# Optimization experiments

Hardware: AMD Instinct MI355X
Metric: run time of the kernel (lower is better)

The kernel has to match this reference:

```python
"""Hybrid conditioned decoder block: parallel short-gated-convolution and multi-scale causal pooling mixers
merged by per-channel sigmoid gates (Griffin-style), followed by a SwiGLU FFN, with adaLN-style
shift/scale/gate conditioning from a per-sequence vector c on every sub-layer, and a final RMSNorm.

Inputs:  x (BATCH, SEQ, D_MODEL) float32, c (BATCH, D_MODEL) float32, plus per-layer weights
         (stacked along a leading DEPTH axis).
Output:  (BATCH, SEQ, D_MODEL).
"""
import jax, jax.numpy as jnp
from jax import lax

D_MODEL = 4096
BATCH = 1
SEQ = 8192
DEPTH = 1

CONV_WIDTH = D_MODEL // 2
CONV_K = 3
POOL_WINDOWS = (2, 4, 8, 16)
N_POOL_GROUPS = len(POOL_WINDOWS)
POOL_WIDTH = D_MODEL // 2
POOL_GROUP = POOL_WIDTH // N_POOL_GROUPS
N_BRANCHES = 2
FFN_HIDDEN = ((8 * D_MODEL // 3 + 255) // 256) * 256
N_MOD = 6
IN_COLS = 3 * CONV_WIDTH + POOL_WIDTH + N_BRANCHES * D_MODEL
EPS = 1e-6


def rms_norm(x, gain):
    x32 = x.astype(jnp.float32)
    y = x32 * lax.rsqrt(jnp.mean(x32 * x32, axis=-1, keepdims=True) + EPS)
    return (y * gain.astype(jnp.float32)).astype(x.dtype)


def modulate(h, shift, scale):
    return h * (1.0 + scale[:, None, :]) + shift[:, None, :]


def causal_short_conv(u, w):
    s = u.shape[1]
    k_width = w.shape[0]
    up = jnp.pad(u, ((0, 0), (k_width - 1, 0), (0, 0)))
    y = w[0] * up[:, 0:s]
    for k in range(1, k_width):
        y = y + w[k] * up[:, k:k + s]
    return y


def causal_mean_minus_self(u, window):
    b, s, ch = u.shape
    u32 = u.astype(jnp.float32)
    cs = jnp.concatenate([jnp.zeros((b, 1, ch), jnp.float32), jnp.cumsum(u32, axis=1)], axis=1)
    hi = cs[:, 1:]
    lo = jnp.pad(cs[:, :s + 1 - window], ((0, 0), (window - 1, 0), (0, 0)))
    count = jnp.minimum(jnp.arange(1, s + 1), window).astype(jnp.float32)[None, :, None]
    return ((hi - lo) / count - u32).astype(u.dtype)


def hybrid_mixer(h, w_in, b_branch_gate, conv_w, w_conv_out, w_pool_group, pool_scale, w_pool_out, w_o):
    b, s, _ = h.shape
    proj = jnp.einsum('bsd,dn->bsn', h, w_in)
    c0 = CONV_WIDTH
    splits = [c0, 2 * c0, 3 * c0, 3 * c0 + POOL_WIDTH, 3 * c0 + POOL_WIDTH + D_MODEL]
    gate_b, gate_c, v, p, g_conv, g_pool = jnp.split(proj, splits, axis=-1)

    y_conv = jnp.einsum('bsc,cd->bsd', gate_b * causal_short_conv(gate_c * v, conv_w), w_conv_out)

    pg = p.reshape(b, s, N_POOL_GROUPS, POOL_GROUP)
    pooled = jnp.stack([causal_mean_minus_self(pg[:, :, g], POOL_WINDOWS[g]) for g in range(N_POOL_GROUPS)], axis=2)
    mixed = jnp.einsum('bsgc,gce->bsge', pooled, w_pool_group).reshape(b, s, POOL_WIDTH) * pool_scale
    y_pool = jnp.einsum('bsc,cd->bsd', mixed, w_pool_out)

    gb_conv, gb_pool = jnp.split(b_branch_gate, 2)
    merged = jax.nn.sigmoid(g_conv + gb_conv) * y_conv + jax.nn.sigmoid(g_pool + gb_pool) * y_pool
    return jnp.einsum('bsd,de->bse', merged, w_o)


def swiglu_ffn(h, w_gate_up, w_down):
    gu = jnp.einsum('bsd,df->bsf', h, w_gate_up)
    g, u = jnp.split(gu, 2, axis=-1)
    return jnp.einsum('bsf,fd->bsd', jax.nn.silu(g) * u, w_down)


def setup_inputs(seed: int = 0) -> dict:
    key = jax.random.key(seed)
    ks = jax.random.split(key, 20)
    f32 = jnp.float32
    nrm = lambda k, shape, scale: jax.random.normal(k, shape, f32) * scale
    return {
        "x": nrm(ks[0], (BATCH, SEQ, D_MODEL), 1.0),
        "c": nrm(ks[1], (BATCH, D_MODEL), 1.0),
        "w_ada": nrm(ks[2], (DEPTH, D_MODEL, N_MOD * D_MODEL), D_MODEL ** -0.5),
        "b_ada": nrm(ks[3], (DEPTH, N_MOD * D_MODEL), 0.02),
        "norm1_gain": 1.0 + nrm(ks[4], (DEPTH, D_MODEL), 0.05),
        "w_in": nrm(ks[5], (DEPTH, D_MODEL, IN_COLS), D_MODEL ** -0.5),
        "b_branch_gate": nrm(ks[6], (DEPTH, N_BRANCHES * D_MODEL), 0.02),
        "conv_w": nrm(ks[7], (DEPTH, CONV_K, CONV_WIDTH), CONV_K ** -0.5),
        "w_conv_out": nrm(ks[8], (DEPTH, CONV_WIDTH, D_MODEL), CONV_WIDTH ** -0.5),
        "w_pool_group": nrm(ks[9], (DEPTH, N_POOL_GROUPS, POOL_GROUP, POOL_GROUP), POOL_GROUP ** -0.5),
        "pool_scale": 1.0 + nrm(ks[10], (DEPTH, POOL_WIDTH), 0.05),
        "w_pool_out": nrm(ks[11], (DEPTH, POOL_WIDTH, D_MODEL), POOL_WIDTH ** -0.5),
        "w_o": nrm(ks[12], (DEPTH, D_MODEL, D_MODEL), D_MODEL ** -0.5),
        "norm2_gain": 1.0 + nrm(ks[13], (DEPTH, D_MODEL), 0.05),
        "w_gate_up": nrm(ks[14], (DEPTH, D_MODEL, 2 * FFN_HIDDEN), D_MODEL ** -0.5),
        "w_down": nrm(ks[15], (DEPTH, FFN_HIDDEN, D_MODEL), FFN_HIDDEN ** -0.5),
        "final_norm_gain": 1.0 + nrm(ks[16], (D_MODEL,), 0.05),
    }


def reference(x, c, w_ada, b_ada, norm1_gain, w_in, b_branch_gate, conv_w, w_conv_out, w_pool_group,
              pool_scale, w_pool_out, w_o, norm2_gain, w_gate_up, w_down, final_norm_gain):
    cs = jax.nn.silu(c)
    for l in range(DEPTH):
        mod = jnp.einsum('bd,dm->bm', cs, w_ada[l]) + b_ada[l]
        shift1, scale1, gate1, shift2, scale2, gate2 = jnp.split(mod, N_MOD, axis=-1)

        h = modulate(rms_norm(x, norm1_gain[l]), shift1, scale1)
        y = hybrid_mixer(h, w_in[l], b_branch_gate[l], conv_w[l], w_conv_out[l], w_pool_group[l],
                         pool_scale[l], w_pool_out[l], w_o[l])
        x = x + gate1[:, None, :] * y

        h = modulate(rms_norm(x, norm2_gain[l]), shift2, scale2)
        x = x + gate2[:, None, :] * swiglu_ffn(h, w_gate_up[l], w_down[l])
    return rms_norm(x, final_norm_gain)
```

## Files before the change

kernel.hip:

```cpp
#include <hip/hip_runtime.h>
#include <cstdio>
#include <cstdint>

#ifndef MK_N_LAUNCHES
#define MK_N_LAUNCHES 1
#endif

namespace pg8 {
#define PG8_LAS __attribute__((address_space(3)))
typedef unsigned short bf16_t;
typedef short bf16x8 __attribute__((ext_vector_type(8)));
typedef float f32x4 __attribute__((ext_vector_type(4)));
typedef unsigned u32x4 __attribute__((ext_vector_type(4)));
constexpr int BM = 256, BK = 64, HALF = 128, HTB = HALF * BK * 2  , STAGE_BYTES = 8 * HTB, NXCD = 8, WGM = 8;

__host__ __device__ __forceinline__ int lds_byte(int r, int c) { const int st = (r >> 4) * 2 + (c >> 5), rr = r & 15, cc = c & 31, ob = rr * 64 + cc * 2; return st * 1024 + (ob ^ (((ob >> 9) & 1) << 5)); }
__host__ __device__ __forceinline__ void stage_rc(int b, int& R, int& C) { const int st = b / 1024, sb = b % 1024, swz = sb ^ (((sb >> 9) & 1) << 5); R = (st >> 1) * 16 + swz / 64; C = (st & 1) * 32 + (swz % 64) / 2; }
__host__ __device__ __forceinline__ int perm32(int rho) { const int n = rho >> 4, i = rho & 15; return 8 * (i >> 2) + 4 * n + (i & 3); }

struct Unit { int pm, pn, half; const char* a; const char* b; };
struct Gemm { int K, lda, ldb; };

template <int MODE> struct Order {
    int nM, nN, nwg, G, c; const char* A; const char* B; size_t a_tile, b_tile;
    __device__ __forceinline__ void init(int M, int N, int G_, int c_, const void* A_, const void* B_, int lda, int ldb) { nM = M / BM; nN = N / BM; nwg = nM * nN; G = G_; c = c_; A = (const char*)A_; B = (const char*)B_; a_tile = (size_t)BM * lda * 2; b_tile = (size_t)BM * ldb * 2; }
    __device__ __forceinline__ bool next(int i, Unit& u) const {
        const int ti = (MODE == 2) ? (i >> 1) : i;
        const long L = (long)ti * G + c; if (L >= nwg) return false;
        int wgid = (int)L; { const int q = nwg / NXCD, r = nwg % NXCD, xcd = wgid % NXCD, off = wgid / NXCD; wgid = (xcd < r ? xcd * (q + 1) : r * (q + 1) + (xcd - r) * q) + off; }
        const int nig = WGM * nN, gid = wgid / nig, fm = gid * WGM, gsz = (nM - fm) < WGM ? (nM - fm) : WGM;
        u.pm = fm + ((wgid % nig) % gsz); u.pn = (wgid % nig) / gsz; u.half = (MODE == 2) ? (i & 1) : 0;
        u.a = A + (size_t)u.pm * a_tile + (MODE == 1 ? (size_t)(u.pn >> 1) * 1024 : 0) + (MODE == 2 ? (size_t)u.half * 4096 : 0);
        u.b = B + (size_t)u.pn * b_tile + (MODE == 2 ? (size_t)u.half * 4096 : 0);
        return true;
    }
};

__device__ __forceinline__ unsigned cvt_pk_bf16(float lo, float hi) { unsigned r; asm volatile("v_cvt_pk_bf16_f32 %0, %1, %2" : "=v"(r) : "v"(lo), "v"(hi)); return r; }
__device__ __forceinline__ float bf_lo(unsigned w) { return __uint_as_float(w << 16); }
__device__ __forceinline__ float bf_hi(unsigned w) { return __uint_as_float(w & 0xffff0000u); }
__device__ __forceinline__ float exp_neg(float x) { return __builtin_amdgcn_exp2f(x * -1.44269504089f); }

struct EpiBf16 {
    static constexpr bool PERM = true;
    bf16_t* O; int ldc; const float* scale;
    __device__ __forceinline__ bool keep(const Unit&) const { return false; }
    __device__ __forceinline__ void operator()(f32x4 (&acc)[2][2][4][2], const Unit& u, int wr, int wc, int fr, int fq) const {
        const int row0 = u.pm * BM + wr * 64 + fr, col0 = u.pn * BM + wc * 32 + 8 * fq;
        f32x4 sv[2][2];
#pragma unroll
        for (int bj = 0; bj < 2; ++bj)
#pragma unroll
            for (int n = 0; n < 2; ++n) sv[bj][n] = scale ? *(const f32x4*)(scale + col0 + bj * HALF + 4 * n) : (f32x4){1.f, 1.f, 1.f, 1.f};
#pragma unroll
        for (int ai = 0; ai < 2; ++ai)
#pragma unroll
            for (int m = 0; m < 4; ++m) { bf16_t* rowp = O + (size_t)(row0 + ai * HALF + m * 16) * ldc + col0;
#pragma unroll
                for (int bj = 0; bj < 2; ++bj) { const f32x4 v0 = acc[ai][bj][m][0] * sv[bj][0], v1 = acc[ai][bj][m][1] * sv[bj][1];
                    u32x4 w; w.x = cvt_pk_bf16(v0[0], v0[1]); w.y = cvt_pk_bf16(v0[2], v0[3]); w.z = cvt_pk_bf16(v1[0], v1[1]); w.w = cvt_pk_bf16(v1[2], v1[3]);
                    *(u32x4*)(rowp + bj * HALF) = w; } }
    }
};
struct EpiMerge {
    static constexpr bool PERM = true;
    const bf16_t* proj; const float* gbias; bf16_t* O;
    __device__ __forceinline__ bool keep(const Unit& u) const { return u.half == 0; }
    __device__ __forceinline__ void operator()(f32x4 (&acc)[2][2][4][2], const Unit& u, int wr, int wc, int fr, int fq) const {
        const int row0 = u.pm * BM + wr * 64 + fr, col0 = u.pn * BM + wc * 32 + 8 * fq;
#pragma unroll
        for (int bj = 0; bj < 2; ++bj) {
            const int col = col0 + bj * HALF;
            const f32x4 bp0 = *(const f32x4*)(gbias + 4096 + col), bp1 = *(const f32x4*)(gbias + 4096 + col + 4);
            if (u.half == 0) {
                const f32x4 bc0 = *(const f32x4*)(gbias + col), bc1 = *(const f32x4*)(gbias + col + 4);
#pragma unroll
                for (int ai = 0; ai < 2; ++ai)
#pragma unroll
                    for (int m = 0; m < 4; ++m) { const bf16_t* rp = proj + (size_t)(row0 + ai * HALF + m * 16) * 16384 + col;
                        const u32x4 gc = *(const u32x4*)(rp + 8192), gp = *(const u32x4*)(rp + 12288);
#pragma unroll
                        for (int e = 0; e < 4; ++e) {
                            const float a0 = fmaxf(bf_lo(gc[e]) + (e < 2 ? bc0[2 * e] : bc1[2 * e - 4]), -60.f), a1 = fmaxf(bf_hi(gc[e]) + (e < 2 ? bc0[2 * e + 1] : bc1[2 * e - 3]), -60.f);
                            const float b0 = fmaxf(bf_lo(gp[e]) + (e < 2 ? bp0[2 * e] : bp1[2 * e - 4]), -60.f), b1 = fmaxf(bf_hi(gp[e]) + (e < 2 ? bp0[2 * e + 1] : bp1[2 * e - 3]), -60.f);
                            const float r0 = (1.f + exp_neg(b0)) * __builtin_amdgcn_rcpf(1.f + exp_neg(a0)), r1 = (1.f + exp_neg(b1)) * __builtin_amdgcn_rcpf(1.f + exp_neg(a1));
                            if (e < 2) { acc[ai][bj][m][0][2 * e] *= r0; acc[ai][bj][m][0][2 * e + 1] *= r1; } else { acc[ai][bj][m][1][2 * e - 4] *= r0; acc[ai][bj][m][1][2 * e - 3] *= r1; } } }
            } else {
#pragma unroll
                for (int ai = 0; ai < 2; ++ai)
#pragma unroll
                    for (int m = 0; m < 4; ++m) { const size_t row = (size_t)(row0 + ai * HALF + m * 16);
                        const u32x4 gp = *(const u32x4*)(proj + row * 16384 + 12288 + col); float s[8];
#pragma unroll
                        for (int e = 0; e < 4; ++e) {
                            const float b0 = fmaxf(bf_lo(gp[e]) + (e < 2 ? bp0[2 * e] : bp1[2 * e - 4]), -60.f), b1 = fmaxf(bf_hi(gp[e]) + (e < 2 ? bp0[2 * e + 1] : bp1[2 * e - 3]), -60.f);
                            s[2 * e] = __builtin_amdgcn_rcpf(1.f + exp_neg(b0)); s[2 * e + 1] = __builtin_amdgcn_rcpf(1.f + exp_neg(b1)); }
                        const f32x4 v0 = acc[ai][bj][m][0], v1 = acc[ai][bj][m][1];
                        u32x4 w; w.x = cvt_pk_bf16(v0[0] * s[0], v0[1] * s[1]); w.y = cvt_pk_bf16(v0[2] * s[2], v0[3] * s[3]); w.z = cvt_pk_bf16(v1[0] * s[4], v1[1] * s[5]); w.w = cvt_pk_bf16(v1[2] * s[6], v1[3] * s[7]);
                        *(u32x4*)(O + row * 4096 + col) = w; }
            }
        }
    }
};
struct EpiResid {
    static constexpr bool PERM = false;
    const float* base; const float* gate; float* out; int ldc;
    __device__ __forceinline__ bool keep(const Unit&) const { return false; }
    __device__ __forceinline__ void operator()(f32x4 (&acc)[2][2][4][2], const Unit& u, int wr, int wc, int fr, int fq) const {
        const int row0 = u.pm * BM + wr * 64 + fr, col0 = u.pn * BM + wc * 32 + 4 * fq;
        f32x4 gv[2][2];
#pragma unroll
        for (int bj = 0; bj < 2; ++bj)
#pragma unroll
            for (int n = 0; n < 2; ++n) gv[bj][n] = *(const f32x4*)(gate + col0 + bj * HALF + n * 16);
#pragma unroll
        for (int ai = 0; ai < 2; ++ai)
#pragma unroll
            for (int m = 0; m < 4; ++m) { const size_t off = (size_t)(row0 + ai * HALF + m * 16) * ldc + col0;
#pragma unroll
                for (int bj = 0; bj < 2; ++bj)
#pragma unroll
                    for (int n = 0; n < 2; ++n) { const f32x4 bs = *(const f32x4*)(base + off + bj * HALF + n * 16); *(f32x4*)(out + off + bj * HALF + n * 16) = bs + gv[bj][n] * acc[ai][bj][m][n]; }
                if (m & 1) asm volatile("" ::: "memory"); }
    }
};
struct EpiSwiglu {
    static constexpr bool PERM = true;
    bf16_t* O; int ldc;
    __device__ __forceinline__ bool keep(const Unit&) const { return false; }
    __device__ __forceinline__ void operator()(f32x4 (&acc)[2][2][4][2], const Unit& u, int wr, int wc, int fr, int fq) const {
        const int row0 = u.pm * BM + wr * 64 + fr, col0 = u.pn * HALF + wc * 32 + 8 * fq;
#pragma unroll
        for (int ai = 0; ai < 2; ++ai)
#pragma unroll
            for (int m = 0; m < 4; ++m) { float o[8];
#pragma unroll
                for (int n = 0; n < 2; ++n)
#pragma unroll
                    for (int e = 0; e < 4; ++e) { const float g = acc[ai][0][m][n][e], up = acc[ai][1][m][n][e]; o[4 * n + e] = g * __builtin_amdgcn_rcpf(1.f + exp_neg(g)) * up; }
                u32x4 w; w.x = cvt_pk_bf16(o[0], o[1]); w.y = cvt_pk_bf16(o[2], o[3]); w.z = cvt_pk_bf16(o[4], o[5]); w.w = cvt_pk_bf16(o[6], o[7]);
                *(u32x4*)(O + (size_t)(row0 + ai * HALF + m * 16) * ldc + col0) = w; }
    }
};

template <class Epi, class Sched, bool ALIGN_EPI = true, bool SP2 = true>
__device__ __forceinline__ void gemm_phase(PG8_LAS unsigned char* lds, const Gemm g, const Sched& S, const Epi& E) {
    const int tid = threadIdx.x, wid = __builtin_amdgcn_readfirstlane(tid >> 6), lane = tid & 63, wr = wid >> 2, wc = wid & 3, fr = lane & 15, fq = lane >> 4;
    const int K = g.K, nt = K / BK;
    unsigned voffA[2], voffB[2];
#pragma unroll
    for (int i = 0; i < 2; ++i) { int R, C; stage_rc(tid * 16 + i * 8192, R, C); const int Rb = Epi::PERM ? ((R & ~31) + perm32(R & 31)) : R;
        voffA[i] = (unsigned)(R * g.lda + C) * 2u; voffB[i] = (unsigned)(Rb * g.ldb + C) * 2u; }
    const size_t kstep = (size_t)(BK * 2);
    const size_t hstepA = (size_t)HALF * g.lda * 2, hstepB = (size_t)HALF * g.ldb * 2;
    const unsigned ldsw = (unsigned)wid * 1024u;
    const int aoff = lds_byte(wr * 64 + fr, fq * 8), boff = lds_byte(wc * 32 + fr, fq * 8);
#define PG8_SA(b, h) (((b) * 2 + (h)) * HTB)
#define PG8_SB(b, h) ((4 + (b) * 2 + (h)) * HTB)
#define PG8_STAGE(bufoff, gbase, voff) do { _Pragma("unroll") for (int _i = 0; _i < 2; ++_i) \
        __builtin_amdgcn_global_load_lds((const unsigned*)((const char*)(gbase) + (voff)[_i]), (PG8_LAS unsigned*)(lds + (bufoff) + ldsw + _i * 8192), 16, 0, 0); } while (0)
#define PG8_LDA(dst, b, h) do { _Pragma("unroll") for (int m = 0; m < 4; ++m) _Pragma("unroll") for (int k = 0; k < 2; ++k) dst[m][k] = *(const PG8_LAS bf16x8*)(lds + PG8_SA(b, h) + aoff + m * 2048 + k * 1024); } while (0)
#define PG8_LDB(dst, b, h) do { _Pragma("unroll") for (int n = 0; n < 2; ++n) _Pragma("unroll") for (int k = 0; k < 2; ++k) dst[n][k] = *(const PG8_LAS bf16x8*)(lds + PG8_SB(b, h) + boff + n * 2048 + k * 1024); } while (0)
#define PG8_MMA(ai, bj, At, Bt) do { __builtin_amdgcn_s_setprio(1); _Pragma("unroll") for (int m = 0; m < 4; ++m) _Pragma("unroll") for (int n = 0; n < 2; ++n) _Pragma("unroll") for (int k = 0; k < 2; ++k) \
        acc[ai][bj][m][n] = __builtin_amdgcn_mfma_f32_16x16x32_bf16(Bt[n][k], At[m][k], acc[ai][bj][m][n], 0, 0, 0); __builtin_amdgcn_s_setprio(0); } while (0)
#define PG8_WAIT_V(n) asm volatile("s_waitcnt vmcnt(" #n ")" ::: "memory")
#define PG8_WAIT_L(n) asm volatile("s_waitcnt lgkmcnt(" #n ")" ::: "memory")
#define PG8_BAR __builtin_amdgcn_s_barrier()
#define PG8_SCHED __builtin_amdgcn_sched_barrier(0)
    Unit cur, nxt; int ui = 0;
    if (!S.next(0, cur)) return;
    f32x4 acc[2][2][4][2];
#pragma unroll
    for (int a = 0; a < 2; ++a)
#pragma unroll
        for (int b = 0; b < 2; ++b)
#pragma unroll
            for (int m = 0; m < 4; ++m)
#pragma unroll
                for (int n = 0; n < 2; ++n) acc[a][b][m][n] = (f32x4){0.f, 0.f, 0.f, 0.f};
    bf16x8 At[4][2], B0[2][2], B1[2][2];
    const char* cA = cur.a; const char* cB = cur.b;
    if constexpr (SP2) {
        PG8_STAGE(PG8_SB(0, 0), cB, voffB); PG8_STAGE(PG8_SB(0, 1), cB + hstepB, voffB); PG8_STAGE(PG8_SA(0, 0), cA, voffA); PG8_STAGE(PG8_SA(0, 1), cA + hstepA, voffA);
        if (wr == 1) PG8_BAR;
        PG8_WAIT_V(2); PG8_BAR;
        PG8_STAGE(PG8_SB(1, 0), cB + kstep, voffB); PG8_STAGE(PG8_SA(1, 0), cA + kstep, voffA); PG8_STAGE(PG8_SB(1, 1), cB + hstepB + kstep, voffB);
        PG8_WAIT_V(6); PG8_BAR;
    } else {
        PG8_STAGE(PG8_SB(0, 0), cB, voffB); PG8_STAGE(PG8_SA(0, 0), cA, voffA); PG8_STAGE(PG8_SB(0, 1), cB + hstepB, voffB); PG8_STAGE(PG8_SA(0, 1), cA + hstepA, voffA);
        if (wr == 1) PG8_BAR;
        PG8_WAIT_V(4); PG8_BAR;
        PG8_STAGE(PG8_SB(1, 0), cB + kstep, voffB); PG8_STAGE(PG8_SA(1, 0), cA + kstep, voffA); PG8_STAGE(PG8_SB(1, 1), cB + hstepB + kstep, voffB);
        PG8_WAIT_V(6); PG8_BAR;
    }
    for (;;) {
        const bool has_next = S.next(ui + 1, nxt);
        const char* nA = has_next ? nxt.a : cA; const char* nB = has_next ? nxt.b : cB;
        for (int t = 0; t < nt; t += 2) {
            const bool last = (t == nt - 2);
            const char* a1 = cA + (size_t)(t + 1) * kstep;
            const char* a2 = last ? nA : cA + (size_t)(t + 2) * kstep; const char* b2 = last ? nB : cB + (size_t)(t + 2) * kstep;
            const char* a3 = a2 + kstep; const char* b3 = b2 + kstep;
            if constexpr (SP2) {
            PG8_LDB(B0, 0, 0); PG8_LDB(B1, 0, 1); PG8_SCHED; PG8_LDA(At, 0, 0); PG8_STAGE(PG8_SA(1, 1), a1 + hstepA, voffA);
            PG8_WAIT_V(8); PG8_WAIT_L(0); PG8_BAR; PG8_MMA(0, 0, At, B0); PG8_MMA(0, 1, At, B1); PG8_BAR; PG8_SCHED;
            PG8_LDA(At, 0, 1); PG8_STAGE(PG8_SB(0, 0), b2, voffB); PG8_STAGE(PG8_SB(0, 1), b2 + hstepB, voffB); PG8_STAGE(PG8_SA(0, 0), a2, voffA);
            PG8_WAIT_V(8); PG8_WAIT_L(0); PG8_BAR; PG8_MMA(1, 0, At, B0); PG8_MMA(1, 1, At, B1); PG8_BAR; PG8_SCHED;
            PG8_LDB(B0, 1, 0); PG8_LDB(B1, 1, 1); PG8_SCHED; PG8_LDA(At, 1, 0); PG8_STAGE(PG8_SA(0, 1), a2 + hstepA, voffA);
            PG8_WAIT_V(8); PG8_WAIT_L(0); PG8_BAR; PG8_MMA(0, 0, At, B0); PG8_MMA(0, 1, At, B1); PG8_BAR; PG8_SCHED;
            PG8_LDA(At, 1, 1); PG8_STAGE(PG8_SB(1, 0), b3, voffB); PG8_STAGE(PG8_SB(1, 1), b3 + hstepB, voffB); PG8_STAGE(PG8_SA(1, 0), a3, voffA);
            PG8_WAIT_V(8); PG8_WAIT_L(0); PG8_BAR; PG8_MMA(1, 0, At, B0); PG8_MMA(1, 1, At, B1); PG8_BAR; PG8_SCHED;
            } else {
            PG8_LDB(B0, 0, 0); PG8_SCHED; PG8_LDA(At, 0, 0); PG8_STAGE(PG8_SA(1, 1), a1 + hstepA, voffA);
            PG8_WAIT_L(8); PG8_BAR; PG8_WAIT_L(0); PG8_MMA(0, 0, At, B0); PG8_BAR; PG8_SCHED;
            PG8_LDB(B1, 0, 1); PG8_STAGE(PG8_SB(0, 0), b2, voffB);
            PG8_BAR; PG8_WAIT_L(0); PG8_MMA(0, 1, At, B1); PG8_BAR;
            PG8_LDA(At, 0, 1); PG8_STAGE(PG8_SA(0, 0), a2, voffA);
            PG8_BAR; PG8_WAIT_L(0); PG8_MMA(1, 0, At, B0); PG8_BAR; PG8_SCHED;
            PG8_STAGE(PG8_SB(0, 1), b2 + hstepB, voffB);
            PG8_WAIT_V(6); PG8_BAR; PG8_MMA(1, 1, At, B1); PG8_BAR;
            PG8_LDB(B0, 1, 0); PG8_SCHED; PG8_LDA(At, 1, 0); PG8_STAGE(PG8_SA(0, 1), a2 + hstepA, voffA);
            PG8_WAIT_L(8); PG8_BAR; PG8_WAIT_L(0); PG8_MMA(0, 0, At, B0); PG8_BAR; PG8_SCHED;
            PG8_LDB(B1, 1, 1); PG8_STAGE(PG8_SB(1, 0), b3, voffB);
            PG8_BAR; PG8_WAIT_L(0); PG8_MMA(0, 1, At, B1); PG8_BAR;
            PG8_LDA(At, 1, 1); PG8_STAGE(PG8_SA(1, 0), a3, voffA);
            PG8_BAR; PG8_WAIT_L(0); PG8_MMA(1, 0, At, B0); PG8_BAR; PG8_SCHED;
            PG8_STAGE(PG8_SB(1, 1), b3 + hstepB, voffB);
            PG8_WAIT_V(6); PG8_BAR; PG8_MMA(1, 1, At, B1); PG8_BAR;
            }
        }
        if constexpr (ALIGN_EPI) { if (wr == 0) PG8_BAR; }
        E(acc, cur, wr, wc, fr, fq);
        if (!has_next) break;
        if (!E.keep(cur)) {
#pragma unroll
        for (int a = 0; a < 2; ++a)
#pragma unroll
            for (int b = 0; b < 2; ++b)
#pragma unroll
                for (int m = 0; m < 4; ++m)
#pragma unroll
                    for (int n = 0; n < 2; ++n) acc[a][b][m][n] = (f32x4){0.f, 0.f, 0.f, 0.f};
        }
        cur = nxt; cA = nA; cB = nB; ++ui;
        if constexpr (ALIGN_EPI) { if (wr == 1) PG8_BAR; }
    }
    PG8_WAIT_V(0);
    if constexpr (!ALIGN_EPI) { if (wr == 0) PG8_BAR; }
    PG8_BAR;
#undef PG8_SA
#undef PG8_SB
#undef PG8_STAGE
#undef PG8_LDA
#undef PG8_LDB
#undef PG8_MMA
#undef PG8_WAIT_V
#undef PG8_WAIT_L
#undef PG8_BAR
#undef PG8_SCHED
}
}

constexpr int NWAVES = 8;
constexpr int N_LAUNCHES = MK_N_LAUNCHES;
constexpr int PER_PHASE = 11;

constexpr int S = 8192, D = 4096, CW = 2048, PW = 2048, PGRP = 512, FF = 11008, INC = 16384, NMODV = 6 * D;
constexpr float EPS = 1e-6f;
constexpr int KSPLIT = 8;

constexpr size_t MiB = 1u << 20;
constexpr size_t WS_CTL = 0, CTL_ZERO_BYTES = 64 * 1024;
constexpr size_t WS_MODP = 1 * MiB;
constexpr size_t WS_MODF = WS_MODP + (size_t)KSPLIT * NMODV * 4;
constexpr size_t WS_WIN = 2 * MiB;
constexpr size_t WS_WCP = 130 * MiB;
constexpr size_t WS_WPG = 162 * MiB;
constexpr size_t WS_WO = 164 * MiB;
constexpr size_t WS_WGU = 196 * MiB;
constexpr size_t WS_WD = 368 * MiB;
constexpr size_t WS_H = 454 * MiB;
constexpr size_t WS_PROJ = 518 * MiB;
constexpr size_t WS_AM = 774 * MiB;
constexpr size_t WS_POOLED = 838 * MiB;
constexpr size_t WS_MERGED = 870 * MiB;
constexpr size_t WS_X1 = 934 * MiB;
constexpr size_t WS_H2 = 1062 * MiB;
constexpr size_t WS_ACT = 1126 * MiB;
constexpr size_t WS_END = 1298 * MiB;
static_assert(WS_MODF + NMODV * 4 <= WS_WIN && WS_ACT + (size_t)S * FF * 2 <= WS_END, "d_ws map");
constexpr int CW_BAR = 1024;
constexpr int RING_OFF = 0, RING_BYTES = 131072;
constexpr int LDSCTL_OFF = RING_BYTES + 8192, MISC_OFF = LDSCTL_OFF;
constexpr int LDS_BYTES = 147456;

#define GAS __attribute__((address_space(1)))
#define LAS __attribute__((address_space(3)))
typedef unsigned short bf16;
typedef unsigned v4u __attribute__((ext_vector_type(4)));
typedef float f32x4 __attribute__((ext_vector_type(4)));
typedef GAS unsigned gu32;
#define RLX_AGENT __ATOMIC_RELAXED, __HIP_MEMORY_SCOPE_AGENT
#define LDS_WAIT() asm volatile("s_waitcnt lgkmcnt(0)" ::: "memory")
__device__ __forceinline__ unsigned pk2(float lo, float hi) { return pg8::cvt_pk_bf16(lo, hi); }
__device__ __forceinline__ void unpack8(const v4u w, float (&f)[8]) {
#pragma unroll
    for (int e = 0; e < 4; ++e) { f[2 * e] = pg8::bf_lo(w[e]); f[2 * e + 1] = pg8::bf_hi(w[e]); } }
__device__ __forceinline__ v4u pack8(const float (&f)[8]) { v4u w; w.x = pk2(f[0], f[1]); w.y = pk2(f[2], f[3]); w.z = pk2(f[4], f[5]); w.w = pk2(f[6], f[7]); return w; }

#define XB_TMO      128
#define XB_XCNT(j)  (256  + 64 * (j))
#define XB_XSUB(j)  (1280 + 64 * (j))
#define XB_XGEN(j)  (2304 + 64 * (j))
#define XB_TOP      3328
#define XB_TOPGEN   3392
#define XCD_BAR_WORDS 3456
#define XB_SPIN_CAP (1u << 18)
static_assert((CW_BAR + XCD_BAR_WORDS) * 4 <= (int)CTL_ZERO_BYTES, "barrier words inside the memset region");

__device__ __forceinline__ unsigned xb_ld(unsigned* p)              { return __hip_atomic_load(p, __ATOMIC_RELAXED, __HIP_MEMORY_SCOPE_AGENT); }
__device__ __forceinline__ unsigned xb_add(unsigned* p, unsigned v) { return __hip_atomic_fetch_add(p, v, __ATOMIC_RELAXED, __HIP_MEMORY_SCOPE_AGENT); }
__device__ __forceinline__ unsigned xb_xcc_id() { return (unsigned)__builtin_amdgcn_s_getreg((3 << 11) | 20) & 0xFu; }
#define XB_SPIN(cond, bar) do { unsigned _sp = 0; while (cond) { __builtin_amdgcn_s_sleep(1); \
    if ((++_sp & 255u) == 0u) { if (xb_ld(&(bar)[XB_TMO])) break; if (_sp > XB_SPIN_CAP) { atomicAdd(&(bar)[XB_TMO], 1u); break; } } } } while (0)

struct XcdBarrier {
    unsigned* bar; unsigned x;
    volatile LAS unsigned* st;
};
__device__ __forceinline__ XcdBarrier xcd_barrier_post(unsigned* bar, volatile LAS unsigned* st) {
    XcdBarrier b; b.bar = bar; b.x = xb_xcc_id(); b.st = st;
    if (threadIdx.x == 0) (void)xb_add(&bar[XB_XCNT(b.x)], 1u);
    return b;
}
__device__ __forceinline__ void xcd_barrier_complete(unsigned* bar, unsigned x, unsigned& nloc, unsigned& nx) {
    const unsigned G = gridDim.x * gridDim.y * gridDim.z;
    unsigned sum, cnt, mine, sp = 0u;
    for (;;) {
        sum = 0u; cnt = 0u; mine = 0u;
#pragma unroll
        for (unsigned j = 0; j < 16; ++j) { const unsigned c = xb_ld(&bar[XB_XCNT(j)]); sum += c; cnt += (c > 0u) ? 1u : 0u; mine = (j == x) ? c : mine; }
        if (sum == G) break;
        __builtin_amdgcn_s_sleep(1);
        if ((++sp & 255u) == 0u) { if (xb_ld(&bar[XB_TMO])) break; if (sp > XB_SPIN_CAP) { atomicAdd(&bar[XB_TMO], 1u); break; } }
    }
    nloc = mine > 0u ? mine : 1u; nx = cnt > 0u ? cnt : 1u;
}
__device__ __forceinline__ void xcd_barrier(const XcdBarrier& b) {
    asm volatile("s_waitcnt vmcnt(0)" ::: "memory");
    __syncthreads();
    if (threadIdx.x == 0) {
        unsigned* bar = b.bar;
        __builtin_amdgcn_s_waitcnt(0);
        unsigned nloc = b.st[0], nx = b.st[1];
        if (nloc == 0u) { xcd_barrier_complete(bar, b.x, nloc, nx); b.st[0] = nloc; b.st[1] = nx; }
        const unsigned old = xb_add(&bar[XB_XSUB(b.x)], 1u);
        const unsigned gen = old / nloc;
        if (old + 1u == (gen + 1u) * nloc) {
            __builtin_amdgcn_fence(__ATOMIC_RELEASE, "agent");
            asm volatile("s_waitcnt vmcnt(0)" ::: "memory");
            const unsigned og = xb_add(&bar[XB_TOP], 1u);
            const unsigned tg = og / nx;
            if (og + 1u == (tg + 1u) * nx) xb_add(&bar[XB_TOPGEN], 1u);
            else XB_SPIN(xb_ld(&bar[XB_TOPGEN]) == tg, bar);
            __builtin_amdgcn_fence(__ATOMIC_ACQUIRE, "agent");
            xb_add(&bar[XB_XGEN(b.x)], 1u);
            asm volatile("s_waitcnt vmcnt(0)" ::: "memory");
        } else {
            XB_SPIN(xb_ld(&bar[XB_XGEN(b.x)]) == gen, bar);
            __builtin_amdgcn_fence(__ATOMIC_ACQUIRE, "agent");
            asm volatile("s_waitcnt vmcnt(0)" ::: "memory");
        }
    }
    __syncthreads();
}

struct Frame {
    LAS unsigned char* lds;
    volatile LAS unsigned* MISC;
    gu32* ctl;
    int tid, lane, wave;
    int vcu, G;
    const float *x, *cvec, *w_ada, *b_ada, *g1, *w_in, *gbias, *conv_w, *w_conv_out, *w_pool_group, *pool_scale, *w_pool_out, *w_o, *g2, *w_gate_up, *w_down, *gf;
    float* out;
    float *MODP, *MODF, *X1;
    bf16 *Win_t, *Wcp_t, *Wpg_t, *Wo_t, *Wgu_t, *Wd_t, *H, *PROJ, *AM, *POOLED, *MERGED, *H2, *ACT;
};

__device__ __forceinline__ float wave_sum(float v) {
#pragma unroll
    for (int o = 1; o < 64; o <<= 1) v += __shfl_xor(v, o);
    return v;
}

__device__ __forceinline__ void tr_item(const float* W, int N, int k0, int n0, bf16* dst, size_t dpitch, LAS float* scr, int lane) {
    const GAS f32x4* src = (const GAS f32x4*)(W + (size_t)(k0 + (lane >> 4)) * N + n0 + 4 * (lane & 15));
    f32x4 v[16];
#pragma unroll
    for (int i = 0; i < 16; ++i) v[i] = src[(size_t)i * N];
#pragma unroll
    for (int i = 0; i < 16; ++i) { LAS float* p = scr + (4 * i + (lane >> 4)) * 65 + 4 * (lane & 15); p[0] = v[i].x; p[1] = v[i].y; p[2] = v[i].z; p[3] = v[i].w; }
    LDS_WAIT(); asm volatile("" ::: "memory");
    const int c = lane >> 3;
#pragma unroll
    for (int j = 0; j < 8; ++j) { const int n = (lane & 7) + 8 * j; const LAS float* s = scr + (8 * c) * 65 + n;
        v4u o; o.x = pk2(s[0 * 65], s[1 * 65]); o.y = pk2(s[2 * 65], s[3 * 65]); o.z = pk2(s[4 * 65], s[5 * 65]); o.w = pk2(s[6 * 65], s[7 * 65]);
        *(GAS v4u*)(dst + (size_t)n * dpitch + 8 * c) = o; }
    LDS_WAIT(); asm volatile("" ::: "memory");
}

__device__ __forceinline__ void p0_prologue(Frame& F) {
    {
        LAS float* cs = (LAS float*)(F.lds);
        LAS float* red = (LAS float*)(F.lds + 16384);
        for (int i = F.tid; i < D; i += NWAVES * 64) { const float c = F.cvec[i]; cs[i] = c / (1.f + __expf(-c)); }
        __syncthreads();
        for (int it = blockIdx.x; it < 96 * KSPLIT; it += F.G) {
            const int cch = it % 96, kr = it / 96, rbase = kr * 512 + F.wave * 64;
            const float* wp = F.w_ada + (size_t)rbase * NMODV + cch * 256 + F.lane * 4;
            f32x4 a = (f32x4){0.f, 0.f, 0.f, 0.f};
#pragma unroll 1
            for (int r0 = 0; r0 < 64; r0 += 16) { f32x4 v[16];
#pragma unroll
                for (int q = 0; q < 16; ++q) v[q] = *(const GAS f32x4*)(wp + (size_t)(r0 + q) * NMODV);
#pragma unroll
                for (int q = 0; q < 16; ++q) a += v[q] * cs[rbase + r0 + q]; }
            *(LAS f32x4*)(red + F.wave * 256 + F.lane * 4) = a;
            __syncthreads();
            if (F.tid < 256) { float s = 0.f;
#pragma unroll
                for (int w = 0; w < 8; ++w) s += red[w * 256 + F.tid];
                F.MODP[(size_t)kr * NMODV + cch * 256 + F.tid] = s; }
            __syncthreads();
        }
    }
    LAS float* scr = (LAS float*)(F.lds + RING_OFF + F.wave * 16640);
    const int gw = F.vcu * NWAVES + F.wave, NGW = F.G * NWAVES;
    constexpr int I_IN = (D / 64) * (INC / 64), I_CV = (CW / 64) * (D / 64), I_PG = 4 * (PGRP / 64) * (PGRP / 64), I_O = (D / 64) * (D / 64), I_GU = (D / 64) * (2 * FF / 64), I_DN = (FF / 64) * (D / 64);
    constexpr int NITEMS = I_IN + 2 * I_CV + I_PG + I_O + I_GU + I_DN;
    for (int it = gw; it < NITEMS; it += NGW) {
        int r = it;
        if (r < I_IN) { const int nb = INC / 64, kb = r / nb, n0 = (r % nb) * 64; tr_item(F.w_in, INC, kb * 64, n0, F.Win_t + (size_t)n0 * D + kb * 64, D, scr, F.lane); continue; } r -= I_IN;
        if (r < I_CV) { const int nb = D / 64, kb = r / nb, n0 = (r % nb) * 64; tr_item(F.w_conv_out, D, kb * 64, n0, F.Wcp_t + (size_t)n0 * D + kb * 64, D, scr, F.lane); continue; } r -= I_CV;
        if (r < I_CV) { const int nb = D / 64, kb = r / nb, n0 = (r % nb) * 64; tr_item(F.w_pool_out, D, kb * 64, n0, F.Wcp_t + (size_t)n0 * D + CW + kb * 64, D, scr, F.lane); continue; } r -= I_CV;
        if (r < I_PG) { const int g = r / 64, q = r % 64, kb = q / 8, n0 = (q % 8) * 64; tr_item(F.w_pool_group + (size_t)g * PGRP * PGRP, PGRP, kb * 64, n0, F.Wpg_t + (size_t)(g * PGRP + n0) * PGRP + kb * 64, PGRP, scr, F.lane); continue; } r -= I_PG;
        if (r < I_O) { const int nb = D / 64, kb = r / nb, n0 = (r % nb) * 64; tr_item(F.w_o, D, kb * 64, n0, F.Wo_t + (size_t)n0 * D + kb * 64, D, scr, F.lane); continue; } r -= I_O;
        if (r < I_GU) { const int nb = 2 * FF / 64, kb = r / nb, n0 = (r % nb) * 64; const int isup = n0 >= FF, nn = isup ? n0 - FF : n0, drow = (nn >> 7) * 256 + isup * 128 + (nn & 127);
            tr_item(F.w_gate_up, 2 * FF, kb * 64, n0, F.Wgu_t + (size_t)drow * D + kb * 64, D, scr, F.lane); continue; } r -= I_GU;
        { const int nb = D / 64, kb = r / nb, n0 = (r % nb) * 64; tr_item(F.w_down, D, kb * 64, n0, F.Wd_t + (size_t)n0 * FF + kb * 64, FF, scr, F.lane); }
    }
}

__device__ __forceinline__ void norm_rows_bf16(Frame& F, const float* src, bf16* dst, const LAS float* Amul, const LAS float* Badd) {
    const int gw = F.vcu * NWAVES + F.wave, NGW = F.G * NWAVES;
    for (int r = gw; r < S; r += NGW) {
        const GAS f32x4* xr = (const GAS f32x4*)(src + (size_t)r * D) + F.lane;
        f32x4 v[16]; float s = 0.f;
#pragma unroll
        for (int j = 0; j < 16; ++j) { v[j] = xr[64 * j]; s += (v[j].x * v[j].x + v[j].y * v[j].y) + (v[j].z * v[j].z + v[j].w * v[j].w); }
        const float rstd = 1.f / sqrtf(wave_sum(s) * (1.f / D) + EPS);
        GAS unsigned long long* o8 = (GAS unsigned long long*)(dst + (size_t)r * D) + F.lane;
#pragma unroll
        for (int j = 0; j < 16; ++j) { const f32x4 a = *(const LAS f32x4*)(Amul + 4 * F.lane + 256 * j), b = *(const LAS f32x4*)(Badd + 4 * F.lane + 256 * j);
            const f32x4 o = v[j] * rstd * a + b;
            o8[64 * j] = (unsigned long long)pk2(o.x, o.y) | ((unsigned long long)pk2(o.z, o.w) << 32); }
    }
}

__device__ __forceinline__ void p1_norm1(Frame& F) {
    LAS float* Amul = (LAS float*)(F.lds); LAS float* Badd = (LAS float*)(F.lds + 16384);
    for (int d = F.tid; d < D; d += NWAVES * 64) { float sh = F.b_ada[d], sc = F.b_ada[D + d];
#pragma unroll
        for (int p = 0; p < KSPLIT; ++p) { sh += F.MODP[(size_t)p * NMODV + d]; sc += F.MODP[(size_t)p * NMODV + D + d]; }
        Amul[d] = F.g1[d] * (1.f + sc); Badd[d] = sh; }
    { const int gt = blockIdx.x * (NWAVES * 64) + F.tid;
      for (int j = gt; j < NMODV; j += F.G * NWAVES * 64) { float s = F.b_ada[j];
#pragma unroll
          for (int p = 0; p < KSPLIT; ++p) s += F.MODP[(size_t)p * NMODV + j];
          F.MODF[j] = s; } }
    __syncthreads();
    norm_rows_bf16(F, F.x, F.H, Amul, Badd);
}
__device__ __forceinline__ void p7_norm2(Frame& F) {
    LAS float* Amul = (LAS float*)(F.lds); LAS float* Badd = (LAS float*)(F.lds + 16384);
    for (int d = F.tid; d < D; d += NWAVES * 64) { Amul[d] = F.g2[d] * (1.f + F.MODF[4 * D + d]); Badd[d] = F.MODF[3 * D + d]; }
    __syncthreads();
    norm_rows_bf16(F, F.X1, F.H2, Amul, Badd);
}
__device__ __forceinline__ void p10_final_norm(Frame& F) {
    const int gw = F.vcu * NWAVES + F.wave, NGW = F.G * NWAVES;
    for (int r = gw; r < S; r += NGW) {
        GAS f32x4* xr = (GAS f32x4*)(F.out + (size_t)r * D) + F.lane;
        f32x4 v[16]; float s = 0.f;
#pragma unroll
        for (int j = 0; j < 16; ++j) { v[j] = xr[64 * j]; s += (v[j].x * v[j].x + v[j].y * v[j].y) + (v[j].z * v[j].z + v[j].w * v[j].w); }
        const float rstd = 1.f / sqrtf(wave_sum(s) * (1.f / D) + EPS);
#pragma unroll
        for (int j = 0; j < 16; ++j) { const f32x4 g = *(const GAS f32x4*)(F.gf + 4 * F.lane + 256 * j); xr[64 * j] = v[j] * rstd * g; }
    }
}

__device__ __forceinline__ void p3_conv_pool(Frame& F) {
    const int gt = blockIdx.x * (NWAVES * 64) + F.tid;
    for (int item = gt; item < (S / 16) * (CW / 8); item += F.G * NWAVES * 64) {
        const int c = (item & 255) * 8, t0 = (item >> 8) * 16;
        {
            float w0[8], w1[8], w2[8];
#pragma unroll
            for (int h = 0; h < 2; ++h) { const f32x4 a = *(const GAS f32x4*)(F.conv_w + c + 4 * h), b = *(const GAS f32x4*)(F.conv_w + CW + c + 4 * h), d = *(const GAS f32x4*)(F.conv_w + 2 * CW + c + 4 * h);
#pragma unroll
                for (int e = 0; e < 4; ++e) { w0[4 * h + e] = a[e]; w1[4 * h + e] = b[e]; w2[4 * h + e] = d[e]; } }
            float u1[8], u2[8];
#pragma unroll
            for (int e = 0; e < 8; ++e) { u1[e] = 0.f; u2[e] = 0.f; }
            if (t0 >= 2) {
                float a[8], b[8];
                unpack8(*(const GAS v4u*)(F.PROJ + (size_t)(t0 - 2) * INC + CW + c), a); unpack8(*(const GAS v4u*)(F.PROJ + (size_t)(t0 - 2) * INC + 2 * CW + c), b);
#pragma unroll
                for (int e = 0; e < 8; ++e) u2[e] = a[e] * b[e];
                unpack8(*(const GAS v4u*)(F.PROJ + (size_t)(t0 - 1) * INC + CW + c), a); unpack8(*(const GAS v4u*)(F.PROJ + (size_t)(t0 - 1) * INC + 2 * CW + c), b);
#pragma unroll
                for (int e = 0; e < 8; ++e) u1[e] = a[e] * b[e];
            }
#pragma unroll 4
            for (int i = 0; i < 16; ++i) { const bf16* rp = F.PROJ + (size_t)(t0 + i) * INC + c;
                float gb[8], gc[8], vv[8], o[8];
                unpack8(*(const GAS v4u*)(rp), gb); unpack8(*(const GAS v4u*)(rp + CW), gc); unpack8(*(const GAS v4u*)(rp + 2 * CW), vv);
#pragma unroll
                for (int e = 0; e < 8; ++e) { const float u0 = gc[e] * vv[e]; o[e] = gb[e] * (w0[e] * u2[e] + w1[e] * u1[e] + w2[e] * u0); u2[e] = u1[e]; u1[e] = u0; }
                *(GAS v4u*)(F.AM + (size_t)(t0 + i) * D + c) = pack8(o); }
        }
        {
            const int W = 2 << (c >> 9);
            const bf16* pp = F.PROJ + 3 * CW + c;
            float sum[8];
#pragma unroll
            for (int e = 0; e < 8; ++e) sum[e] = 0.f;
            for (int j = (t0 - W + 1 > 0 ? t0 - W + 1 : 0); j < t0; ++j) { float a[8]; unpack8(*(const GAS v4u*)(pp + (size_t)j * INC), a);
#pragma unroll
                for (int e = 0; e < 8; ++e) sum[e] += a[e]; }
#pragma unroll 4
            for (int i = 0; i < 16; ++i) { const int t = t0 + i; float pn[8], po[8], o[8];
                unpack8(*(const GAS v4u*)(pp + (size_t)t * INC), pn);
                const int told = t - W + 1;
                if (told >= 0) unpack8(*(const GAS v4u*)(pp + (size_t)told * INC), po); else {
#pragma unroll
                    for (int e = 0; e < 8; ++e) po[e] = 0.f; }
                const float inv = 1.f / (float)(t + 1 < W ? t + 1 : W);
#pragma unroll
                for (int e = 0; e < 8; ++e) { sum[e] += pn[e]; o[e] = sum[e] * inv - pn[e]; sum[e] -= po[e]; }
                *(GAS v4u*)(F.POOLED + (size_t)t * PW + c) = pack8(o); }
        }
    }
}

struct Args { const float* in[17]; float* out; unsigned char* ws; int ph_lo, ph_hi; };
__global__ void __launch_bounds__(NWAVES * 64, 2) mk_fwd(Args args) {
    extern __shared__ __attribute__((aligned(16))) unsigned char lds[];
    Frame F;
    F.lds = (LAS unsigned char*)lds;
    F.MISC = (volatile LAS unsigned*)(F.lds + MISC_OFF);
    F.tid = threadIdx.x; F.lane = F.tid & 63; F.wave = __builtin_amdgcn_readfirstlane(F.tid >> 6);
    F.G = gridDim.x; { const int bx = blockIdx.x; F.vcu = (F.G % 8 == 0) ? (bx % 8) * (F.G / 8) + bx / 8 : bx; }
    unsigned char* ws = args.ws;
    F.ctl = (gu32*)(ws + WS_CTL);
    F.x = args.in[0]; F.cvec = args.in[1]; F.w_ada = args.in[2]; F.b_ada = args.in[3]; F.g1 = args.in[4]; F.w_in = args.in[5]; F.gbias = args.in[6]; F.conv_w = args.in[7];
    F.w_conv_out = args.in[8]; F.w_pool_group = args.in[9]; F.pool_scale = args.in[10]; F.w_pool_out = args.in[11]; F.w_o = args.in[12]; F.g2 = args.in[13]; F.w_gate_up = args.in[14]; F.w_down = args.in[15]; F.gf = args.in[16];
    F.out = args.out;
    F.MODP = (float*)(ws + WS_MODP); F.MODF = (float*)(ws + WS_MODF); F.X1 = (float*)(ws + WS_X1);
    F.Win_t = (bf16*)(ws + WS_WIN); F.Wcp_t = (bf16*)(ws + WS_WCP); F.Wpg_t = (bf16*)(ws + WS_WPG); F.Wo_t = (bf16*)(ws + WS_WO); F.Wgu_t = (bf16*)(ws + WS_WGU); F.Wd_t = (bf16*)(ws + WS_WD);
    F.H = (bf16*)(ws + WS_H); F.PROJ = (bf16*)(ws + WS_PROJ); F.AM = (bf16*)(ws + WS_AM); F.POOLED = (bf16*)(ws + WS_POOLED); F.MERGED = (bf16*)(ws + WS_MERGED); F.H2 = (bf16*)(ws + WS_H2); F.ACT = (bf16*)(ws + WS_ACT);
    for (int u = F.tid; u < 32; u += NWAVES * 64) F.MISC[u] = 0u;
    __syncthreads();
    XcdBarrier bar; bar.bar = (unsigned*)(F.ctl + CW_BAR); bar.x = 0; bar.st = nullptr;
    if (N_LAUNCHES == 1) bar = xcd_barrier_post((unsigned*)(F.ctl + CW_BAR), F.MISC + 8);
#define GRID_BAR() do { if (N_LAUNCHES == 1) xcd_barrier(bar); } while (0)
    const int lo = args.ph_lo, hi = args.ph_hi;
#define IN(k) (lo <= (k) && (k) < hi)
#define BOTH(k) (IN(k) && IN((k) + 1))

    if (IN(0)) { p0_prologue(F); if (BOTH(0)) GRID_BAR(); }
    if (IN(1)) { p1_norm1(F); if (BOTH(1)) GRID_BAR(); }
    if (IN(2)) {
        pg8::Gemm g{D, D, D}; pg8::Order<0> O; O.init(S, INC, F.G, (int)blockIdx.x, F.H, F.Win_t, D, D);
        pg8::EpiBf16 E{F.PROJ, INC, nullptr};
        pg8::gemm_phase<pg8::EpiBf16, pg8::Order<0>>(F.lds + RING_OFF, g, O, E);
        if (BOTH(2)) GRID_BAR();
    }
    if (IN(3)) { p3_conv_pool(F); if (BOTH(3)) GRID_BAR(); }
    if (IN(4)) {
        pg8::Gemm g{PGRP, PW, PGRP}; pg8::Order<1> O; O.init(S, PW, F.G, (int)blockIdx.x, F.POOLED, F.Wpg_t, PW, PGRP);
        pg8::EpiBf16 E{F.AM + CW, D, F.pool_scale};
        pg8::gemm_phase<pg8::EpiBf16, pg8::Order<1>>(F.lds + RING_OFF, g, O, E);
        if (BOTH(4)) GRID_BAR();
    }
    if (IN(5)) {
        pg8::Gemm g{CW, D, D}; pg8::Order<2> O; O.init(S, D, F.G, (int)blockIdx.x, F.AM, F.Wcp_t, D, D);
        pg8::EpiMerge E{F.PROJ, F.gbias, F.MERGED};
        pg8::gemm_phase<pg8::EpiMerge, pg8::Order<2>>(F.lds + RING_OFF, g, O, E);
        if (BOTH(5)) GRID_BAR();
    }
    if (IN(6)) {
        pg8::Gemm g{D, D, D}; pg8::Order<0> O; O.init(S, D, F.G, (int)blockIdx.x, F.MERGED, F.Wo_t, D, D);
        pg8::EpiResid E{F.x, F.MODF + 2 * D, F.X1, D};
        pg8::gemm_phase<pg8::EpiResid, pg8::Order<0>>(F.lds + RING_OFF, g, O, E);
        if (BOTH(6)) GRID_BAR();
    }
    if (IN(7)) { p7_norm2(F); if (BOTH(7)) GRID_BAR(); }
    if (IN(8)) {
        pg8::Gemm g{D, D, D}; pg8::Order<0> O; O.init(S, 2 * FF, F.G, (int)blockIdx.x, F.H2, F.Wgu_t, D, D);
        pg8::EpiSwiglu E{F.ACT, FF};
        pg8::gemm_phase<pg8::EpiSwiglu, pg8::Order<0>>(F.lds + RING_OFF, g, O, E);
        if (BOTH(8)) GRID_BAR();
    }
    if (IN(9)) {
        pg8::Gemm g{FF, FF, FF}; pg8::Order<0> O; O.init(S, D, F.G, (int)blockIdx.x, F.ACT, F.Wd_t, FF, FF);
        pg8::EpiResid E{F.X1, F.MODF + 5 * D, F.out, D};
        pg8::gemm_phase<pg8::EpiResid, pg8::Order<0>>(F.lds + RING_OFF, g, O, E);
        if (BOTH(9)) GRID_BAR();
    }
    if (IN(10)) { p10_final_norm(F); }
#undef IN
#undef BOTH
#undef GRID_BAR
}

extern "C" void kernel_launch(void* const* d_in, const int* in_sizes, int n_in, void* d_out, int out_size, void* d_ws, size_t ws_size, hipStream_t stream) {
    static int grid = 0;
    if (grid == 0) {
        if (n_in != 17 || in_sizes[0] != S * D || out_size != S * D || ws_size < WS_END) { fprintf(stderr, "kernel_launch: unexpected shapes (n_in %d, in0 %d, out %d, ws %zu); nothing launched\n", n_in, n_in > 0 ? in_sizes[0] : -1, out_size, ws_size); grid = -1; return; }
        int dev = 0, cus = 0, per_cu = 0;
        if (hipGetDevice(&dev) != hipSuccess || hipDeviceGetAttribute(&cus, hipDeviceAttributeMultiprocessorCount, dev) != hipSuccess) { fprintf(stderr, "kernel_launch: device query failed\n"); grid = -1; return; }
        if (hipFuncSetAttribute((const void*)mk_fwd, hipFuncAttributeMaxDynamicSharedMemorySize, LDS_BYTES) != hipSuccess) { fprintf(stderr, "kernel_launch: hipFuncSetAttribute failed\n"); grid = -1; return; }
        if (hipOccupancyMaxActiveBlocksPerMultiprocessor(&per_cu, (const void*)mk_fwd, NWAVES * 64, LDS_BYTES) != hipSuccess || per_cu < 1)
            fprintf(stderr, "kernel_launch: note: occupancy query reports %d workgroups per CU\n", per_cu);
        (void)hipGetLastError();
        grid = cus;
    }
    if (grid < 0) return;
    if (hipMemsetAsync((char*)d_ws + WS_CTL, 0, CTL_ZERO_BYTES, stream) != hipSuccess) { fprintf(stderr, "kernel_launch: hipMemsetAsync failed\n"); return; }
    Args a{};
    for (int i = 0; i < 17; ++i) a.in[i] = (const float*)d_in[i];
    a.out = (float*)d_out; a.ws = (unsigned char*)d_ws;
    if (N_LAUNCHES == 1) { a.ph_lo = 0; a.ph_hi = PER_PHASE; hipLaunchKernelGGL(mk_fwd, dim3(grid), dim3(NWAVES * 64), LDS_BYTES, stream, a); }
    else for (int p = 0; p < PER_PHASE; ++p) { a.ph_lo = p; a.ph_hi = p + 1; hipLaunchKernelGGL(mk_fwd, dim3(grid), dim3(NWAVES * 64), LDS_BYTES, stream, a); }
    const hipError_t le = hipPeekAtLastError();
    if (le != hipSuccess) fprintf(stderr, "kernel_launch: launch failed: %s\n", hipGetErrorName(le));
}
```

Before: 3.546 ms.

## Defer w_down transpose into idle workgroups of the gate-up GEMM tail

The w_down fp32-to-bf16 transpose moves out of the prologue weight-conversion phase. It now runs at the end of phase 8, only on workgroups left idle in the last round of the gate-up GEMM tile schedule. A new double-buffered load/emit routine overlaps global loads of the next 64x64 tile with LDS transposition of the current one. The intent is to shorten the prologue and fill the tail imbalance of the FFN up-projection. The change also adds off-by-default probe macros for duplicating phases and zero-input GEMMs.

Result: no change. 3.545 ms (-0.0%).

```diff
diff --git a/kernel.hip b/kernel.hip
--- a/kernel.hip
+++ b/kernel.hip
@@ -2,6 +2,12 @@
 #include <cstdio>
 #include <cstdint>
 
+#ifndef PROBE_DUP
+#define PROBE_DUP 0
+#endif
+#ifndef PROBE_ZERO
+#define PROBE_ZERO 0
+#endif
 #ifndef MK_N_LAUNCHES
 #define MK_N_LAUNCHES 1
 #endif
@@ -143,7 +149,13 @@
     }
 };
 
-template <class Epi, class Sched, bool ALIGN_EPI = true, bool SP2 = true>
+#ifndef CFG_ALIGN
+#define CFG_ALIGN true
+#endif
+#ifndef CFG_SP2
+#define CFG_SP2 true
+#endif
+template <class Epi, class Sched, bool ALIGN_EPI = CFG_ALIGN, bool SP2 = CFG_SP2>
 __device__ __forceinline__ void gemm_phase(PG8_LAS unsigned char* lds, const Gemm g, const Sched& S, const Epi& E) {
     const int tid = threadIdx.x, wid = __builtin_amdgcn_readfirstlane(tid >> 6), lane = tid & 63, wr = wid >> 2, wc = wid & 3, fr = lane & 15, fq = lane >> 4;
     const int K = g.K, nt = K / BK;
@@ -289,6 +301,7 @@
 constexpr size_t WS_ACT = 1126 * MiB;
 constexpr size_t WS_END = 1298 * MiB;
 static_assert(WS_MODF + NMODV * 4 <= WS_WIN && WS_ACT + (size_t)S * FF * 2 <= WS_END, "d_ws map");
+constexpr int CW_QWD = 64;
 constexpr int CW_BAR = 1024;
 constexpr int RING_OFF = 0, RING_BYTES = 131072;
 constexpr int LDSCTL_OFF = RING_BYTES + 8192, MISC_OFF = LDSCTL_OFF;
@@ -437,7 +450,7 @@
     LAS float* scr = (LAS float*)(F.lds + RING_OFF + F.wave * 16640);
     const int gw = F.vcu * NWAVES + F.wave, NGW = F.G * NWAVES;
     constexpr int I_IN = (D / 64) * (INC / 64), I_CV = (CW / 64) * (D / 64), I_PG = 4 * (PGRP / 64) * (PGRP / 64), I_O = (D / 64) * (D / 64), I_GU = (D / 64) * (2 * FF / 64), I_DN = (FF / 64) * (D / 64);
-    constexpr int NITEMS = I_IN + 2 * I_CV + I_PG + I_O + I_GU + I_DN;
+    constexpr int NITEMS = I_IN + 2 * I_CV + I_PG + I_O + I_GU;
     for (int it = gw; it < NITEMS; it += NGW) {
         int r = it;
         if (r < I_IN) { const int nb = INC / 64, kb = r / nb, n0 = (r % nb) * 64; tr_item(F.w_in, INC, kb * 64, n0, F.Win_t + (size_t)n0 * D + kb * 64, D, scr, F.lane); continue; } r -= I_IN;
@@ -446,8 +459,43 @@
         if (r < I_PG) { const int g = r / 64, q = r % 64, kb = q / 8, n0 = (q % 8) * 64; tr_item(F.w_pool_group + (size_t)g * PGRP * PGRP, PGRP, kb * 64, n0, F.Wpg_t + (size_t)(g * PGRP + n0) * PGRP + kb * 64, PGRP, scr, F.lane); continue; } r -= I_PG;
         if (r < I_O) { const int nb = D / 64, kb = r / nb, n0 = (r % nb) * 64; tr_item(F.w_o, D, kb * 64, n0, F.Wo_t + (size_t)n0 * D + kb * 64, D, scr, F.lane); continue; } r -= I_O;
         if (r < I_GU) { const int nb = 2 * FF / 64, kb = r / nb, n0 = (r % nb) * 64; const int isup = n0 >= FF, nn = isup ? n0 - FF : n0, drow = (nn >> 7) * 256 + isup * 128 + (nn & 127);
-            tr_item(F.w_gate_up, 2 * FF, kb * 64, n0, F.Wgu_t + (size_t)drow * D + kb * 64, D, scr, F.lane); continue; } r -= I_GU;
-        { const int nb = D / 64, kb = r / nb, n0 = (r % nb) * 64; tr_item(F.w_down, D, kb * 64, n0, F.Wd_t + (size_t)n0 * FF + kb * 64, FF, scr, F.lane); }
+            tr_item(F.w_gate_up, 2 * FF, kb * 64, n0, F.Wgu_t + (size_t)drow * D + kb * 64, D, scr, F.lane); }
+    }
+}
+__device__ __forceinline__ void tr_load(const float* W, int N, int k0, int n0, int lane, f32x4 (&v)[16]) {
+    const GAS f32x4* src = (const GAS f32x4*)(W + (size_t)(k0 + (lane >> 4)) * N + n0 + 4 * (lane & 15));
+#pragma unroll
+    for (int i = 0; i < 16; ++i) v[i] = src[(size_t)i * N];
+}
+__device__ __forceinline__ void tr_emit(const f32x4 (&v)[16], bf16* dst, size_t dpitch, LAS float* scr, int lane) {
+#pragma unroll
+    for (int i = 0; i < 16; ++i) { LAS float* p = scr + (4 * i + (lane >> 4)) * 65 + 4 * (lane & 15); p[0] = v[i].x; p[1] = v[i].y; p[2] = v[i].z; p[3] = v[i].w; }
+    LDS_WAIT(); asm volatile("" ::: "memory");
+    const int c = lane >> 3;
+#pragma unroll
+    for (int j = 0; j < 8; ++j) { const int n = (lane & 7) + 8 * j; const LAS float* s = scr + (8 * c) * 65 + n;
+        v4u o; o.x = pk2(s[0 * 65], s[1 * 65]); o.y = pk2(s[2 * 65], s[3 * 65]); o.z = pk2(s[4 * 65], s[5 * 65]); o.w = pk2(s[6 * 65], s[7 * 65]);
+        *(GAS v4u*)(dst + (size_t)n * dpitch + 8 * c) = o; }
+    LDS_WAIT(); asm volatile("" ::: "memory");
+}
+__device__ __forceinline__ void p8_tail_convert_wd(Frame& F) {
+    constexpr int I_DN = (FF / 64) * (D / 64), NB = D / 64;
+    const int nunits = (S / 256) * (2 * FF / 256), rounds = (nunits + F.G - 1) / F.G, nshort = rounds * F.G - nunits;
+    int w0, nw;
+    if (nshort > 0) { if ((int)blockIdx.x < F.G - nshort) return; w0 = ((int)blockIdx.x - (F.G - nshort)) * NWAVES + F.wave; nw = nshort * NWAVES; }
+    else { w0 = (int)blockIdx.x * NWAVES + F.wave; nw = F.G * NWAVES; }
+    LAS float* scr = (LAS float*)(F.lds + RING_OFF + F.wave * 16640);
+    f32x4 va[16], vb[16];
+    int ia = w0;
+    if (ia < I_DN) tr_load(F.w_down, D, (ia / NB) * 64, (ia % NB) * 64, F.lane, va);
+    while (ia < I_DN) {
+        const int ib = ia + nw;
+        if (ib < I_DN) tr_load(F.w_down, D, (ib / NB) * 64, (ib % NB) * 64, F.lane, vb);
+        tr_emit(va, F.Wd_t + (size_t)((ia % NB) * 64) * FF + (ia / NB) * 64, FF, scr, F.lane);
+        if (ib >= I_DN) break;
+        ia = ib + nw;
+        if (ia < I_DN) tr_load(F.w_down, D, (ia / NB) * 64, (ia % NB) * 64, F.lane, va);
+        tr_emit(vb, F.Wd_t + (size_t)((ib % NB) * 64) * FF + (ib / NB) * 64, FF, scr, F.lane);
     }
 }
 
@@ -577,46 +625,49 @@
 #define GRID_BAR() do { if (N_LAUNCHES == 1) xcd_barrier(bar); } while (0)
     const int lo = args.ph_lo, hi = args.ph_hi;
 #define IN(k) (lo <= (k) && (k) < hi)
+#define REPS(k) (((PROBE_DUP >> (k)) & 1) ? 2 : 1)
 #define BOTH(k) (IN(k) && IN((k) + 1))
 
-    if (IN(0)) { p0_prologue(F); if (BOTH(0)) GRID_BAR(); }
-    if (IN(1)) { p1_norm1(F); if (BOTH(1)) GRID_BAR(); }
+    if (IN(0)) { for (int rep = 0; rep < REPS(0); ++rep) { p0_prologue(F); __syncthreads(); } if (BOTH(0)) GRID_BAR(); }
+    if (IN(1)) { for (int rep = 0; rep < REPS(1); ++rep) { p1_norm1(F); __syncthreads(); } if (BOTH(1)) GRID_BAR(); }
     if (IN(2)) {
         pg8::Gemm g{D, D, D}; pg8::Order<0> O; O.init(S, INC, F.G, (int)blockIdx.x, F.H, F.Win_t, D, D);
         pg8::EpiBf16 E{F.PROJ, INC, nullptr};
-        pg8::gemm_phase<pg8::EpiBf16, pg8::Order<0>>(F.lds + RING_OFF, g, O, E);
+        if (PROBE_ZERO) { pg8::Order<0> OZ; OZ.init(S, INC, F.G, (int)blockIdx.x, ws + WS_END, ws + WS_END + 64 * MiB, D, D); pg8::gemm_phase<pg8::EpiBf16, pg8::Order<0>>(F.lds + RING_OFF, g, OZ, E); }
+        for (int rep = 0; rep < REPS(2); ++rep) pg8::gemm_phase<pg8::EpiBf16, pg8::Order<0>>(F.lds + RING_OFF, g, O, E);
         if (BOTH(2)) GRID_BAR();
     }
-    if (IN(3)) { p3_conv_pool(F); if (BOTH(3)) GRID_BAR(); }
+    if (IN(3)) { for (int rep = 0; rep < REPS(3); ++rep) p3_conv_pool(F); if (BOTH(3)) GRID_BAR(); }
     if (IN(4)) {
         pg8::Gemm g{PGRP, PW, PGRP}; pg8::Order<1> O; O.init(S, PW, F.G, (int)blockIdx.x, F.POOLED, F.Wpg_t, PW, PGRP);
         pg8::EpiBf16 E{F.AM + CW, D, F.pool_scale};
-        pg8::gemm_phase<pg8::EpiBf16, pg8::Order<1>>(F.lds + RING_OFF, g, O, E);
+        for (int rep = 0; rep < REPS(4); ++rep) pg8::gemm_phase<pg8::EpiBf16, pg8::Order<1>>(F.lds + RING_OFF, g, O, E);
         if (BOTH(4)) GRID_BAR();
     }
     if (IN(5)) {
         pg8::Gemm g{CW, D, D}; pg8::Order<2> O; O.init(S, D, F.G, (int)blockIdx.x, F.AM, F.Wcp_t, D, D);
         pg8::EpiMerge E{F.PROJ, F.gbias, F.MERGED};
-        pg8::gemm_phase<pg8::EpiMerge, pg8::Order<2>>(F.lds + RING_OFF, g, O, E);
+        for (int rep = 0; rep < REPS(5); ++rep) pg8::gemm_phase<pg8::EpiMerge, pg8::Order<2>>(F.lds + RING_OFF, g, O, E);
         if (BOTH(5)) GRID_BAR();
     }
     if (IN(6)) {
         pg8::Gemm g{D, D, D}; pg8::Order<0> O; O.init(S, D, F.G, (int)blockIdx.x, F.MERGED, F.Wo_t, D, D);
         pg8::EpiResid E{F.x, F.MODF + 2 * D, F.X1, D};
-        pg8::gemm_phase<pg8::EpiResid, pg8::Order<0>>(F.lds + RING_OFF, g, O, E);
+        for (int rep = 0; rep < REPS(6); ++rep) pg8::gemm_phase<pg8::EpiResid, pg8::Order<0>>(F.lds + RING_OFF, g, O, E);
         if (BOTH(6)) GRID_BAR();
     }
-    if (IN(7)) { p7_norm2(F); if (BOTH(7)) GRID_BAR(); }
+    if (IN(7)) { for (int rep = 0; rep < REPS(7); ++rep) { p7_norm2(F); __syncthreads(); } if (BOTH(7)) GRID_BAR(); }
     if (IN(8)) {
         pg8::Gemm g{D, D, D}; pg8::Order<0> O; O.init(S, 2 * FF, F.G, (int)blockIdx.x, F.H2, F.Wgu_t, D, D);
         pg8::EpiSwiglu E{F.ACT, FF};
-        pg8::gemm_phase<pg8::EpiSwiglu, pg8::Order<0>>(F.lds + RING_OFF, g, O, E);
+        for (int rep = 0; rep < REPS(8); ++rep) pg8::gemm_phase<pg8::EpiSwiglu, pg8::Order<0>>(F.lds + RING_OFF, g, O, E);
+        p8_tail_convert_wd(F);
         if (BOTH(8)) GRID_BAR();
     }
     if (IN(9)) {
         pg8::Gemm g{FF, FF, FF}; pg8::Order<0> O; O.init(S, D, F.G, (int)blockIdx.x, F.ACT, F.Wd_t, FF, FF);
         pg8::EpiResid E{F.X1, F.MODF + 5 * D, F.out, D};
-        pg8::gemm_phase<pg8::EpiResid, pg8::Order<0>>(F.lds + RING_OFF, g, O, E);
+        for (int rep = 0; rep < REPS(9); ++rep) pg8::gemm_phase<pg8::EpiResid, pg8::Order<0>>(F.lds + RING_OFF, g, O, E);
         if (BOTH(9)) GRID_BAR();
     }
     if (IN(10)) { p10_final_norm(F); }
@@ -639,6 +690,7 @@
     }
     if (grid < 0) return;
     if (hipMemsetAsync((char*)d_ws + WS_CTL, 0, CTL_ZERO_BYTES, stream) != hipSuccess) { fprintf(stderr, "kernel_launch: hipMemsetAsync failed\n"); return; }
+    if (PROBE_ZERO) (void)hipMemsetAsync((char*)d_ws + WS_END, 0, 192 * MiB, stream);
     Args a{};
     for (int i = 0; i < 17; ++i) a.in[i] = (const float*)d_in[i];
     a.out = (float*)d_out; a.ws = (unsigned char*)d_ws;
```
